# Kernel tuning notes

Measured on AMD Instinct MI355X. Metric: run time of the kernel, lower is better.

The kernel has to match this reference:

```python
"""Hybrid bidirectional encoder trunk: DEPTH pre-norm residual layers, each with one
parallel-head-group token mixer (differential attention | LongNet-style dilated
sliding-window attention | multi-head latent attention) followed by a gated MLP with
a centred depthwise convolution, then a final RMSNorm.

Inputs : x (BATCH, SEQ, D_MODEL) float32 plus per-layer parameters stacked on a
         leading DEPTH axis.
Output : (BATCH, SEQ, D_MODEL).
"""
import math
import jax, jax.numpy as jnp
from jax import lax
import numpy as np

D_MODEL = 1024
BATCH = 16
SEQ = 2048
DEPTH = 4

D_MIX = D_MODEL
A_HEADS = 4
A_QK_DIM = 32
A_V_DIM = 64
B_HEADS = 4
B_DIM = 64
B_CONFIGS = ((128, 1), (512, 4), (2048, 16))
B_BLOCK = 64
C_HEADS = 8
C_NOPE = 64
C_ROPE = 32
C_V = 64
C_Q_RANK = 256
C_KV_RANK = 128
ROPE_BASE = 10000.0
D_FF = 2816
CONV_W = 3
Q_BLOCK = 128
EPS = 1e-6
NEG = -1e30

A_Q_COLS = A_HEADS * 2 * A_QK_DIM
A_K_COLS = A_HEADS * 2 * A_QK_DIM
A_V_COLS = A_HEADS * A_V_DIM
B_COLS = B_HEADS * B_DIM
IN_SPLITS = (A_Q_COLS, A_K_COLS, A_V_COLS, B_COLS, B_COLS, B_COLS,
             C_Q_RANK, C_KV_RANK, C_ROPE)
N_IN = sum(IN_SPLITS)


def _alibi_slopes():
    n = A_HEADS + B_HEADS
    s = (2.0 ** (-8.0 * np.arange(1, n + 1) / n)).astype(np.float32)
    return jnp.asarray(s[0::2]), jnp.asarray(s[1::2])


def _rmsnorm(x, g):
    xf = x.astype(jnp.float32)
    y = xf * lax.rsqrt(jnp.mean(xf * xf, axis=-1, keepdims=True) + EPS)
    return (y * g.astype(jnp.float32)).astype(x.dtype)


def _heads(t, n_heads):
    b, s, _ = t.shape
    return t.reshape(b, s, n_heads, -1).transpose(0, 2, 1, 3)


def _merge_heads(t):
    b, h, s, d = t.shape
    return t.transpose(0, 2, 1, 3).reshape(b, s, h * d)


def _rope(t, cos, sin):
    half = t.shape[-1] // 2
    t1 = t[..., :half].astype(jnp.float32)
    t2 = t[..., half:].astype(jnp.float32)
    return jnp.concatenate([t1 * cos - t2 * sin, t2 * cos + t1 * sin], axis=-1).astype(t.dtype)


def _sweep_queries(block_fn, qs):
    b, h, s, _ = qs[0].shape
    nq = s // Q_BLOCK
    blocks = tuple(q.reshape(b, h, nq, Q_BLOCK, q.shape[-1]).transpose(2, 0, 1, 3, 4) for q in qs)
    out = lax.map(lambda a: block_fn(a[0], *a[1]), (jnp.arange(nq), blocks))
    return out.transpose(1, 2, 0, 3, 4).reshape(b, h, s, -1)


def _diff_attention(q1, q2, k1, k2, v, lam, slopes):
    s_len = k1.shape[2]
    scale = A_QK_DIM ** -0.5
    kpos = jnp.arange(s_len)

    def block(i, qb1, qb2):
        qpos = i * Q_BLOCK + jnp.arange(Q_BLOCK)
        dist = jnp.abs(qpos[:, None] - kpos[None, :]).astype(jnp.float32)
        bias = -slopes[:, None, None] * dist
        s1 = jnp.einsum('bhqd,bhkd->bhqk', qb1, k1).astype(jnp.float32) * scale + bias
        s2 = jnp.einsum('bhqd,bhkd->bhqk', qb2, k2).astype(jnp.float32) * scale + bias
        p = jax.nn.softmax(s1, axis=-1) - lam * jax.nn.softmax(s2, axis=-1)
        return jnp.einsum('bhqk,bhkd->bhqd', p.astype(v.dtype), v)

    return _sweep_queries(block, (q1, q2))


def _dilated_branch(q, k, v, window, dil, slopes):
    """Each query t attends to t + dil*j, |j| <= window/(2*dil), keys gathered by stride.
    Returns the branch output (B,H,S,D) and its log softmax denominator (B,H,S)."""
    b, h, s_len, d = q.shape
    half = window // (2 * dil)
    L = s_len // dil
    nb = -(-L // B_BLOCK)
    lp = nb * B_BLOCK
    scale = d ** -0.5

    def to_sub(t):
        t = t.reshape(b, h, L, dil, d).transpose(0, 1, 3, 2, 4)
        return jnp.pad(t, ((0, 0), (0, 0), (0, 0), (0, lp - L), (0, 0)))

    def band(t):
        tb = t.reshape(b, h, dil, nb, B_BLOCK, d)
        tb = jnp.pad(tb, ((0, 0), (0, 0), (0, 0), (1, 1), (0, 0), (0, 0)))
        return jnp.concatenate([tb[:, :, :, :-2], tb[:, :, :, 1:-1], tb[:, :, :, 2:]], axis=4)

    qb = to_sub(q).reshape(b, h, dil, nb, B_BLOCK, d)
    kb = band(to_sub(k))
    vb = band(to_sub(v))
    sc = jnp.einsum('bhrnqd,bhrnkd->bhrnqk', qb, kb).astype(jnp.float32) * scale
    a_idx = jnp.arange(B_BLOCK)
    c_idx = jnp.arange(3 * B_BLOCK)
    rel = c_idx[None, :] - B_BLOCK - a_idx[:, None]
    kidx = (jnp.arange(nb)[:, None, None] - 1) * B_BLOCK + c_idx[None, None, :]
    valid = (jnp.abs(rel) <= half)[None] & (kidx >= 0) & (kidx < L)
    dist = (dil * jnp.abs(rel)).astype(jnp.float32)
    bias = -slopes[:, None, None, None, None] * dist
    sc = jnp.where(valid, sc + bias, NEG)
    m = jnp.max(sc, axis=-1, keepdims=True)
    p = jnp.exp(sc - m)
    den = jnp.sum(p, axis=-1, keepdims=True)
    o = jnp.einsum('bhrnqk,bhrnkd->bhrnqd', (p / den).astype(v.dtype), vb)
    lse = (m + jnp.log(den))[..., 0]
    o = o.reshape(b, h, dil, lp, d)[:, :, :, :L].transpose(0, 1, 3, 2, 4).reshape(b, h, s_len, d)
    lse = lse.reshape(b, h, dil, lp)[:, :, :, :L].transpose(0, 1, 3, 2).reshape(b, h, s_len)
    return o, lse


def _dilated_attention(q, k, v, slopes):
    outs, lses = [], []
    for window, dil in B_CONFIGS:
        o, lse = _dilated_branch(q, k, v, window, dil, slopes)
        outs.append(o)
        lses.append(lse)
    w = jax.nn.softmax(jnp.stack(lses, axis=0), axis=0)
    o = jnp.sum(w[..., None] * jnp.stack(outs, axis=0).astype(jnp.float32), axis=0)
    return o.astype(q.dtype)


def _mla_attention(q_nope, q_rope, k_nope, k_rope, v):
    scale = (C_NOPE + C_ROPE) ** -0.5

    def block(i, qn, qr):
        s = (jnp.einsum('bhqd,bhkd->bhqk', qn, k_nope)
             + jnp.einsum('bhqr,bkr->bhqk', qr, k_rope)).astype(jnp.float32) * scale
        p = jax.nn.softmax(s, axis=-1)
        return jnp.einsum('bhqk,bhkd->bhqd', p.astype(v.dtype), v)

    return _sweep_queries(block, (q_nope, q_rope))


def setup_inputs(seed: int = 0) -> dict:
    key = jax.random.key(seed)
    ks = jax.random.split(key, 20)
    f32 = jnp.float32

    def nrm(k, shape, scale):
        return jax.random.normal(k, shape, f32) * scale

    def gain(k, shape):
        return 1.0 + 0.01 * jax.random.normal(k, shape, f32)

    return {
        "x": jax.random.normal(ks[0], (BATCH, SEQ, D_MODEL), f32),
        "w_in": nrm(ks[1], (DEPTH, D_MODEL, N_IN), D_MODEL ** -0.5),
        "g_attn": gain(ks[2], (DEPTH, D_MODEL)),
        "a_lq1": nrm(ks[3], (DEPTH, A_QK_DIM), 0.1),
        "a_lk1": nrm(ks[4], (DEPTH, A_QK_DIM), 0.1),
        "a_lq2": nrm(ks[5], (DEPTH, A_QK_DIM), 0.1),
        "a_lk2": nrm(ks[6], (DEPTH, A_QK_DIM), 0.1),
        "a_subln": gain(ks[7], (DEPTH, A_V_DIM)),
        "c_g_q": gain(ks[8], (DEPTH, C_Q_RANK)),
        "c_w_uq": nrm(ks[9], (DEPTH, C_Q_RANK, C_HEADS * (C_NOPE + C_ROPE)), C_Q_RANK ** -0.5),
        "c_g_kv": gain(ks[10], (DEPTH, C_KV_RANK)),
        "c_w_ukv": nrm(ks[11], (DEPTH, C_KV_RANK, C_HEADS * (C_NOPE + C_V)), C_KV_RANK ** -0.5),
        "w_out": nrm(ks[12], (DEPTH, D_MIX, D_MODEL), D_MIX ** -0.5),
        "g_ffn": gain(ks[13], (DEPTH, D_MODEL)),
        "w_up": nrm(ks[14], (DEPTH, D_MODEL, 2 * D_FF), D_MODEL ** -0.5),
        "conv_w": nrm(ks[15], (DEPTH, CONV_W, 2 * D_FF), CONV_W ** -0.5),
        "conv_b": nrm(ks[16], (DEPTH, 2 * D_FF), 0.01),
        "w_down": nrm(ks[17], (DEPTH, D_FF, D_MODEL), D_FF ** -0.5),
        "g_final": gain(ks[18], (D_MODEL,)),
    }


def reference(x, w_in, g_attn, a_lq1, a_lk1, a_lq2, a_lk2, a_subln, c_g_q, c_w_uq,
              c_g_kv, c_w_ukv, w_out, g_ffn, w_up, conv_w, conv_b, w_down, g_final):
    b, s_len, _ = x.shape
    slopes_a, slopes_b = _alibi_slopes()
    pos = jnp.arange(s_len, dtype=jnp.float32)
    inv_freq = ROPE_BASE ** (-jnp.arange(0, C_ROPE, 2, dtype=jnp.float32) / C_ROPE)
    ang = pos[:, None] * inv_freq[None, :]
    cos, sin = jnp.cos(ang), jnp.sin(ang)
    split_idx = [int(i) for i in np.cumsum(IN_SPLITS)[:-1]]

    for l in range(DEPTH):
        h = _rmsnorm(x, g_attn[l])
        proj = h @ w_in[l]
        a_q, a_k, a_v, b_q, b_k, b_v, c_q, c_kv, c_kr = jnp.split(proj, split_idx, axis=-1)

        a_q = a_q.reshape(b, s_len, A_HEADS, 2, A_QK_DIM).transpose(0, 2, 3, 1, 4)
        a_k = a_k.reshape(b, s_len, A_HEADS, 2, A_QK_DIM).transpose(0, 2, 3, 1, 4)
        lam_init = 0.8 - 0.6 * math.exp(-0.3 * l)
        lam = (jnp.exp(jnp.sum(a_lq1[l].astype(jnp.float32) * a_lk1[l].astype(jnp.float32)))
               - jnp.exp(jnp.sum(a_lq2[l].astype(jnp.float32) * a_lk2[l].astype(jnp.float32)))
               + lam_init)
        a_o = _diff_attention(a_q[:, :, 0], a_q[:, :, 1], a_k[:, :, 0], a_k[:, :, 1],
                              _heads(a_v, A_HEADS), lam, slopes_a)
        a_o = _rmsnorm(a_o, a_subln[l]) * (1.0 - lam_init)
        a_out = _merge_heads(a_o)

        b_o = _dilated_attention(_heads(b_q, B_HEADS), _heads(b_k, B_HEADS),
                                 _heads(b_v, B_HEADS), slopes_b)
        b_out = _merge_heads(b_o)

        cq = _rmsnorm(c_q, c_g_q[l]) @ c_w_uq[l]
        cq = cq.reshape(b, s_len, C_HEADS, C_NOPE + C_ROPE)
        q_nope = cq[..., :C_NOPE].transpose(0, 2, 1, 3)
        q_rope = _rope(cq[..., C_NOPE:], cos[:, None, :], sin[:, None, :]).transpose(0, 2, 1, 3)
        ckv = (_rmsnorm(c_kv, c_g_kv[l]) @ c_w_ukv[l]).reshape(b, s_len, C_HEADS, C_NOPE + C_V)
        k_nope = ckv[..., :C_NOPE].transpose(0, 2, 1, 3)
        c_v = ckv[..., C_NOPE:].transpose(0, 2, 1, 3)
        k_rope = _rope(c_kr, cos, sin)
        c_out = _merge_heads(_mla_attention(q_nope, q_rope, k_nope, k_rope, c_v))

        mix = jnp.concatenate([a_out, b_out, c_out], axis=-1)
        x = x + mix @ w_out[l]

        h = _rmsnorm(x, g_ffn[l])
        u = h @ w_up[l]
        up = jnp.pad(u, ((0, 0), (1, 1), (0, 0)))
        cw = conv_w[l]
        u = up[:, :-2] * cw[0] + up[:, 1:-1] * cw[1] + up[:, 2:] * cw[2] + conv_b[l]
        gate, val = u[..., :D_FF], u[..., D_FF:]
        x = x + (jax.nn.silu(gate) * val) @ w_down[l]

    return _rmsnorm(x, g_final)
```

## Files before the change

### kernel.hip

```cpp
#include <hip/hip_runtime.h>
#include <hip/hip_cooperative_groups.h>
#include <cstdint>
#include <cstdio>
namespace cg = cooperative_groups;

#define LAS __attribute__((address_space(3)))
typedef unsigned short bf16_t;
typedef short bf16x8 __attribute__((ext_vector_type(8)));
typedef short s16x4 __attribute__((ext_vector_type(4)));
typedef float f32x4 __attribute__((ext_vector_type(4)));
typedef float f32x2 __attribute__((ext_vector_type(2)));
typedef float f32x16 __attribute__((ext_vector_type(16)));
typedef unsigned u32x4 __attribute__((ext_vector_type(4)));
typedef unsigned u32x2 __attribute__((ext_vector_type(2)));
typedef __bf16 bf16x2_t __attribute__((ext_vector_type(2)));

constexpr int T_TOK = 32768, SEQ = 2048, DM = 1024, DEPTH = 4;
constexpr int NPROJ = 2048, NIN = 1952, DFF = 2816, NUP = 5632;
constexpr int NCQ = 768, NCKV = 1024;
constexpr float EPS = 1e-6f;
constexpr float LOG2E = 1.4426950408889634f;

constexpr size_t MiB = 1u << 20;
constexpr size_t WS_LAM = 512 * 1024;
constexpr size_t WS_COS = 576 * 1024, WS_SIN = 704 * 1024;
constexpr size_t WS_W = 1 * MiB;
constexpr size_t W_IN = 0, W_OUT = W_IN + (size_t)NPROJ * DM * 2, W_UP = W_OUT + (size_t)DM * DM * 2, W_DOWN = W_UP + (size_t)NUP * DM * 2,
                 W_UQ = W_DOWN + (size_t)DM * DFF * 2, W_UKV = W_UQ + (size_t)NCQ * 256 * 2, W_LAYER = W_UKV + (size_t)NCKV * 128 * 2;
static_assert(W_LAYER * DEPTH <= 93 * MiB, "weights");
constexpr size_t WS_XB = 94 * MiB, WS_PROJ = 158 * MiB, WS_CQ = 286 * MiB, WS_CKV = 334 * MiB, WS_MIX = 398 * MiB;
constexpr size_t WS_SSQA = 462 * MiB, WS_SSQB = 464 * MiB, WS_SSQQ = 466 * MiB, WS_SSQKV = 467 * MiB, WS_END = 468 * MiB;
constexpr size_t WS_ACT = 158 * MiB, WS_UBND = 334 * MiB;
static_assert(WS_ACT + (size_t)T_TOK * DFF * 2 <= WS_UBND && WS_UBND + (size_t)512 * 4 * NUP * 2 <= WS_MIX, "overlay");

constexpr int LDS_BYTES = 147456;
#ifndef MK_SKIP
#define MK_SKIP 0
#endif

struct Params {
    const float* x; const float* w_in; const float* g_attn; const float* a_lq1; const float* a_lk1; const float* a_lq2; const float* a_lk2;
    const float* a_subln; const float* c_g_q; const float* c_w_uq; const float* c_g_kv; const float* c_w_ukv; const float* w_out; const float* g_ffn;
    const float* w_up; const float* conv_w; const float* conv_b; const float* w_down; const float* g_final;
    float* out; unsigned char* ws;
};

__device__ __forceinline__ unsigned cvtpk(float lo, float hi) { f32x2 v = {lo, hi}; bf16x2_t b = __builtin_convertvector(v, bf16x2_t); return __builtin_bit_cast(unsigned, b); }
__device__ __forceinline__ float bf2f(unsigned short b) { return __uint_as_float((unsigned)b << 16); }
__device__ __forceinline__ float wave_sum(float v) {
#pragma unroll
    for (int o = 1; o < 64; o <<= 1) v += __shfl_xor(v, o);
    return v;
}
__device__ __forceinline__ float ld_agent(const float* p) { return __hip_atomic_load(p, __ATOMIC_RELAXED, __HIP_MEMORY_SCOPE_AGENT); }
template <int NS> __device__ __forceinline__ float ssq_sum(const float* p) {
    float t = 0.f;
#pragma unroll
    for (int i = 0; i < NS / 4; ++i) { const f32x4 v = *(const f32x4*)(p + 4 * i); t += (v[0] + v[1]) + (v[2] + v[3]); }
    return t;
}
__device__ __forceinline__ float fast_exp2(float x) { return __builtin_amdgcn_exp2f(x); }
__device__ __forceinline__ float fast_rcp(float x) { return __builtin_amdgcn_rcpf(x); }

namespace pg8 {
constexpr int BM = 256, BK = 64, HALF = 128, HTB = HALF * BK * 2, STAGE_BYTES = 8 * HTB, NXCD = 8, WGM = 8;
__host__ __device__ __forceinline__ int lds_byte(int r, int c) { const int st = (r >> 4) * 2 + (c >> 5), rr = r & 15, cc = c & 31, ob = rr * 64 + cc * 2; return st * 1024 + (ob ^ (((ob >> 9) & 1) << 5)); }
__host__ __device__ __forceinline__ void stage_rc(int b, int& R, int& C) { const int st = b / 1024, sb = b % 1024, swz = sb ^ (((sb >> 9) & 1) << 5); R = (st >> 1) * 16 + swz / 64; C = (st & 1) * 32 + (swz % 64) / 2; }
__host__ __device__ __forceinline__ int perm32(int rho) { const int n = rho >> 4, i = rho & 15; return 8 * (i >> 2) + 4 * n + (i & 3); }
struct Unit { int pm, pn; };
struct Gemm { const bf16_t* A; const bf16_t* Bt; int M, N, K, lda; };
struct StaticOrder {
    int nM, nN, nwg, G, c;
    __device__ void init(int M, int N, int G_, int c_) { nM = M / BM; nN = N / BM; nwg = nM * nN; G = G_; c = c_; }
    __device__ bool next(int i, Unit& u) const {
        const long L = (long)i * G + c; if (L >= nwg) return false;
        int wgid = (int)L; { const int q = nwg / NXCD, r = nwg % NXCD, xcd = wgid % NXCD, off = wgid / NXCD; wgid = (xcd < r ? xcd * (q + 1) : r * (q + 1) + (xcd - r) * q) + off; }
        const int nig = WGM * nN, gid = wgid / nig, fm = gid * WGM, gsz = (nM - fm) < WGM ? (nM - fm) : WGM;
        u.pm = fm + ((wgid % nig) % gsz); u.pn = (wgid % nig) / gsz; return true;
    }
};

template <class Epi>
__device__ __forceinline__ void gemm_phase(LAS unsigned char* lds, const Gemm g, const Epi& E) {
    int tid = threadIdx.x; asm volatile("" : "+v"(tid));
    const int wid = __builtin_amdgcn_readfirstlane(tid >> 6), lane = tid & 63, wr = wid >> 2, wc = wid & 3, fr = lane & 15, fq = lane >> 4;
    int K = g.K, lda = g.lda; asm volatile("" : "+s"(K), "+s"(lda));
    const int nt = K / BK;
    StaticOrder S; S.init(g.M, g.N, (int)gridDim.x, (int)blockIdx.x);
    unsigned voffA[2], voffB[2];
#pragma unroll
    for (int i = 0; i < 2; ++i) { int R, C; stage_rc(tid * 16 + i * 8192, R, C); const int Rb = Epi::PERM ? ((R & ~31) + perm32(R & 31)) : R;
        voffA[i] = (unsigned)(R * lda + C) * 2u; voffB[i] = (unsigned)(Rb * K + C) * 2u; }
    const size_t kstep = (size_t)(BK * 2);
    const size_t hstepA = (size_t)HALF * lda * 2, hstepB = (size_t)HALF * K * 2;
    const size_t tstepA = 2 * hstepA, tstepB = 2 * hstepB;
    const unsigned ldsw = (unsigned)wid * 1024u;
    const int aoff = lds_byte(wr * 64 + fr, fq * 8), boff = lds_byte(wc * 32 + fr, fq * 8);
#define PG8_SA(b, h) (((b) * 2 + (h)) * HTB)
#define PG8_SB(b, h) ((4 + (b) * 2 + (h)) * HTB)
#define PG8_STAGE(bufoff, gbase, voff) do { _Pragma("unroll") for (int _i = 0; _i < 2; ++_i) \
        __builtin_amdgcn_global_load_lds((const unsigned*)((const char*)(gbase) + (voff)[_i]), (LAS unsigned*)(lds + (bufoff) + ldsw + _i * 8192), 16, 0, 0); } while (0)
#define PG8_LDA(dst, b, h) do { _Pragma("unroll") for (int m = 0; m < 4; ++m) _Pragma("unroll") for (int k = 0; k < 2; ++k) dst[m][k] = *(const LAS bf16x8*)(lds + PG8_SA(b, h) + aoff + m * 2048 + k * 1024); } while (0)
#define PG8_LDB(dst, b, h) do { _Pragma("unroll") for (int n = 0; n < 2; ++n) _Pragma("unroll") for (int k = 0; k < 2; ++k) dst[n][k] = *(const LAS bf16x8*)(lds + PG8_SB(b, h) + boff + n * 2048 + k * 1024); } while (0)
#define PG8_MMA(ai, bj, At, Bt) do { __builtin_amdgcn_s_setprio(1); _Pragma("unroll") for (int m = 0; m < 4; ++m) _Pragma("unroll") for (int n = 0; n < 2; ++n) _Pragma("unroll") for (int k = 0; k < 2; ++k) \
        acc[ai][bj][m][n] = __builtin_amdgcn_mfma_f32_16x16x32_bf16(Bt[n][k], At[m][k], acc[ai][bj][m][n], 0, 0, 0); __builtin_amdgcn_s_setprio(0); } while (0)
#define PG8_WAIT_V(n) asm volatile("s_waitcnt vmcnt(" #n ")" ::: "memory")
#define PG8_WAIT_L(n) asm volatile("s_waitcnt lgkmcnt(" #n ")" ::: "memory")
#define PG8_BAR __builtin_amdgcn_s_barrier()
#define PG8_SCHED __builtin_amdgcn_sched_barrier(0)
    Unit cur, nxt; int ui = 0;
    if (!S.next(0, cur)) return;
    f32x4 acc[2][2][4][2];
#pragma unroll
    for (int a = 0; a < 2; ++a)
#pragma unroll
        for (int b = 0; b < 2; ++b)
#pragma unroll
            for (int m = 0; m < 4; ++m)
#pragma unroll
                for (int n = 0; n < 2; ++n) acc[a][b][m][n] = (f32x4){0.f, 0.f, 0.f, 0.f};
    bf16x8 At[4][2], B0[2][2], B1[2][2];
    const char* cA = (const char*)g.A + (size_t)cur.pm * tstepA; const char* cB = (const char*)g.Bt + (size_t)cur.pn * tstepB;
    PG8_STAGE(PG8_SB(0, 0), cB, voffB); PG8_STAGE(PG8_SB(0, 1), cB + hstepB, voffB); PG8_STAGE(PG8_SA(0, 0), cA, voffA); PG8_STAGE(PG8_SA(0, 1), cA + hstepA, voffA);
    if (wr == 1) PG8_BAR;
    PG8_WAIT_V(2); PG8_BAR;
    PG8_STAGE(PG8_SB(1, 0), cB + kstep, voffB); PG8_STAGE(PG8_SA(1, 0), cA + kstep, voffA); PG8_STAGE(PG8_SB(1, 1), cB + hstepB + kstep, voffB);
    PG8_WAIT_V(6); PG8_BAR;
    for (;;) {
        const bool has_next = S.next(ui + 1, nxt);
        const char* nA = has_next ? (const char*)g.A + (size_t)nxt.pm * tstepA : cA; const char* nB = has_next ? (const char*)g.Bt + (size_t)nxt.pn * tstepB : cB;
        for (int t = 0; t < nt; t += 2) {
            const bool last = (t == nt - 2);
            const char* a1 = cA + (size_t)(t + 1) * kstep;
            const char* a2 = last ? nA : cA + (size_t)(t + 2) * kstep; const char* b2 = last ? nB : cB + (size_t)(t + 2) * kstep;
            const char* a3 = a2 + kstep; const char* b3 = b2 + kstep;
            PG8_LDB(B0, 0, 0); PG8_LDB(B1, 0, 1); PG8_SCHED; PG8_LDA(At, 0, 0); PG8_STAGE(PG8_SA(1, 1), a1 + hstepA, voffA);
            PG8_WAIT_V(8); PG8_WAIT_L(0); PG8_BAR; PG8_MMA(0, 0, At, B0); PG8_MMA(0, 1, At, B1); PG8_BAR; PG8_SCHED;
            PG8_LDA(At, 0, 1); PG8_STAGE(PG8_SB(0, 0), b2, voffB); PG8_STAGE(PG8_SB(0, 1), b2 + hstepB, voffB); PG8_STAGE(PG8_SA(0, 0), a2, voffA);
            PG8_WAIT_V(8); PG8_WAIT_L(0); PG8_BAR; PG8_MMA(1, 0, At, B0); PG8_MMA(1, 1, At, B1); PG8_BAR; PG8_SCHED;
            PG8_LDB(B0, 1, 0); PG8_LDB(B1, 1, 1); PG8_SCHED; PG8_LDA(At, 1, 0); PG8_STAGE(PG8_SA(0, 1), a2 + hstepA, voffA);
            PG8_WAIT_V(8); PG8_WAIT_L(0); PG8_BAR; PG8_MMA(0, 0, At, B0); PG8_MMA(0, 1, At, B1); PG8_BAR; PG8_SCHED;
            PG8_LDA(At, 1, 1); PG8_STAGE(PG8_SB(1, 0), b3, voffB); PG8_STAGE(PG8_SB(1, 1), b3 + hstepB, voffB); PG8_STAGE(PG8_SA(1, 0), a3, voffA);
            PG8_WAIT_V(8); PG8_WAIT_L(0); PG8_BAR; PG8_MMA(1, 0, At, B0); PG8_MMA(1, 1, At, B1); PG8_BAR; PG8_SCHED;
        }
        if (wr == 0) PG8_BAR;
        E(acc, cur, wr, wc, fr, fq);
        if (!has_next) break;
#pragma unroll
        for (int a = 0; a < 2; ++a)
#pragma unroll
            for (int b = 0; b < 2; ++b)
#pragma unroll
                for (int m = 0; m < 4; ++m)
#pragma unroll
                    for (int n = 0; n < 2; ++n) acc[a][b][m][n] = (f32x4){0.f, 0.f, 0.f, 0.f};
        cur = nxt; cA = nA; cB = nB; ++ui;
        if (wr == 1) PG8_BAR;
    }
    PG8_WAIT_V(0);
    PG8_BAR;
#undef PG8_SA
#undef PG8_SB
#undef PG8_STAGE
#undef PG8_LDA
#undef PG8_LDB
#undef PG8_MMA
#undef PG8_WAIT_V
#undef PG8_WAIT_L
#undef PG8_BAR
#undef PG8_SCHED
}
}
using pg8::Unit;
typedef f32x4 (&AccRef)[2][2][4][2];

__device__ __forceinline__ void rope8(f32x4& v0, f32x4& v1, const float* cosr, const float* sinr, int fq) {
    const int j0 = 8 * (fq & 1);
    const f32x4 c0 = *(const f32x4*)(cosr + j0), c1 = *(const f32x4*)(cosr + j0 + 4), s0 = *(const f32x4*)(sinr + j0), s1 = *(const f32x4*)(sinr + j0 + 4);
    const float sg = (fq < 2) ? -1.f : 1.f;
#pragma unroll
    for (int i = 0; i < 4; ++i) {
        const float p0 = __shfl_xor(v0[i], 32), p1 = __shfl_xor(v1[i], 32);
        v0[i] = v0[i] * c0[i] + sg * p0 * s0[i]; v1[i] = v1[i] * c1[i] + sg * p1 * s1[i];
    }
}

struct EpiProj {
    static constexpr bool PERM = true;
    bf16_t* O; const float* ssqx; float* ssqq; float* ssqkv; const float* cost; const float* sint;
    __device__ __forceinline__ void operator()(AccRef acc, const Unit& u, int wr, int wc, int fr, int fq) const {
// ... 223 lines not shown
                if (MODE != 0) {
                    if (mp) asm volatile("" ::: "memory");
                    const LAS float* tp = tab + (kt * 64 + hf * 32 + 4 * hi - qpos + 2047);
#pragma unroll
                    for (int r = 0; r < 16; ++r) { s0[r] = s0[r] * c + tp[(r & 3) + 8 * (r >> 2)]; rm = fmaxf(rm, s0[r]); }
                } else {
#pragma unroll
                    for (int r = 0; r < 16; ++r) { s0[r] *= c; rm = fmaxf(rm, s0[r]); }
                }
                rm = xmax(rm);
                const float mn = fmaxf(mrun[mp], rm);
                if (__any(mn > mrun[mp])) {
                    const float al = fast_exp2(mrun[mp] - mn); lrun[mp] *= al;
#pragma unroll
                    for (int r = 0; r < 16; ++r) { o[mp][0][r] *= al; o[mp][1][r] *= al; }
                    mrun[mp] = mn;
                }
                float ls = 0.f;
#pragma unroll
                for (int r = 0; r < 16; ++r) { s0[r] = fast_exp2(s0[r] - mn); ls += s0[r]; }
                lrun[mp] += ls;
                u32x4 w;
                w.x = cvtpk(s0[0], s0[1]); w.y = cvtpk(s0[2], s0[3]); w.z = cvtpk(s0[4], s0[5]); w.w = cvtpk(s0[6], s0[7]); pw[mp][0] = __builtin_bit_cast(bf16x8, w);
                w.x = cvtpk(s0[8], s0[9]); w.y = cvtpk(s0[10], s0[11]); w.z = cvtpk(s0[12], s0[13]); w.w = cvtpk(s0[14], s0[15]); pw[mp][1] = __builtin_bit_cast(bf16x8, w);
            }
#pragma unroll
            for (int dv = 0; dv < 2; ++dv)
#pragma unroll
                for (int k2 = 0; k2 < 2; ++k2) {
                    const int ks = 2 * hf + k2;
                    const s16x4 lo = vtr(vb + dv * 4096 + ks * 1024), hh = vtr(vb + dv * 4096 + ks * 1024 + 512);
                    const bf16x8 vf = (bf16x8){lo[0], lo[1], lo[2], lo[3], hh[0], hh[1], hh[2], hh[3]};
#pragma unroll
                    for (int mp = 0; mp < NMAP; ++mp) o[mp][dv] = __builtin_amdgcn_mfma_f32_32x32x16_bf16(vf, pw[mp][k2], o[mp][dv], 0, 0, 0);
                }
        }
        if (kt + 1 < kt1) AT_LSTORE(buf ^ 1);
        __syncthreads();
    }
#undef AT_GLOAD
#undef AT_LSTORE
    bf16_t* orow = mix + (rowbase + qpos) * DM + ocol + 4 * hi;
    if (MODE != 1) {
        const float inv = 1.f / xsum(lrun[0]);
#pragma unroll
        for (int d = 0; d < 2; ++d)
#pragma unroll
            for (int g = 0; g < 4; ++g) {
                u32x2 w; w.x = cvtpk(o[0][d][4 * g] * inv, o[0][d][4 * g + 1] * inv); w.y = cvtpk(o[0][d][4 * g + 2] * inv, o[0][d][4 * g + 3] * inv);
                *(u32x2*)(orow + 32 * d + 8 * g) = w;
            }
    } else {
        const float lam = __hip_atomic_load((const float*)(P.ws + WS_LAM) + layer, __ATOMIC_RELAXED, __HIP_MEMORY_SCOPE_AGENT);
        const float lam_init = 0.8f - 0.6f * expf(-0.3f * (float)layer);
        const float i1 = 1.f / xsum(lrun[0]), i2 = lam / xsum(lrun[NMAP - 1]);
        float ss = 0.f;
#pragma unroll
        for (int d = 0; d < 2; ++d)
#pragma unroll
            for (int r = 0; r < 16; ++r) { const float v = o[0][d][r] * i1 - o[NMAP - 1][d][r] * i2; o[0][d][r] = v; ss += v * v; }
        ss = xsum(ss);
        const float sc = rsqrtf(ss * (1.0f / 64.0f) + EPS) * (1.f - lam_init);
        const float* gn = P.a_subln + layer * 64 + 4 * hi;
#pragma unroll
        for (int d = 0; d < 2; ++d)
#pragma unroll
            for (int g = 0; g < 4; ++g) {
                const f32x4 gv = *(const f32x4*)(gn + 32 * d + 8 * g);
                u32x2 w; w.x = cvtpk(o[0][d][4 * g] * sc * gv[0], o[0][d][4 * g + 1] * sc * gv[1]); w.y = cvtpk(o[0][d][4 * g + 2] * sc * gv[2], o[0][d][4 * g + 3] * sc * gv[3]);
                *(u32x2*)(orow + 32 * d + 8 * g) = w;
            }
    }
}

__device__ __forceinline__ void transpose_item(const float* W, int K, int Nsrc, const float* g, bf16_t* WT, int n0_dst, int n0_src, int k0, LAS float* scr, int lane) {
#pragma unroll 8
    for (int i = 0; i < 32; ++i) { const int kk = 2 * i + (lane >> 5);
        float v = 0.f; if (n0_src >= 0) { v = W[(size_t)(k0 + kk) * Nsrc + n0_src + (lane & 31)]; if (g) v *= g[k0 + kk]; }
        scr[kk * 33 + (lane & 31)] = v; }
    asm volatile("s_waitcnt lgkmcnt(0)" ::: "memory");
    const int c = lane & 7;
#pragma unroll
    for (int j = 0; j < 4; ++j) { const int n = (lane >> 3) + 8 * j; const LAS float* s = scr + (8 * c) * 33 + n;
        u32x4 o; o.x = cvtpk(s[0 * 33], s[1 * 33]); o.y = cvtpk(s[2 * 33], s[3 * 33]); o.z = cvtpk(s[4 * 33], s[5 * 33]); o.w = cvtpk(s[6 * 33], s[7 * 33]);
        *(u32x4*)(WT + (size_t)(n0_dst + n) * K + k0 + 8 * c) = o; }
    asm volatile("s_waitcnt lgkmcnt(0)" ::: "memory");
}

__device__ __forceinline__ void zero_f32(float* p, int n) { for (int i = blockIdx.x * 512 + threadIdx.x; i < n; i += gridDim.x * 512) p[i] = 0.f; }

__device__ __forceinline__ void prologue(const Params& P, LAS unsigned char* lds) {
    const int tid = threadIdx.x, lane = tid & 63, wave = tid >> 6;
    const int gw = blockIdx.x * 8 + wave, NGW = gridDim.x * 8;
    LAS float* scr = (LAS float*)(lds + wave * 16384);
    constexpr int I_IN = 16 * 64, I_OUT = 16 * 32, I_UP = 16 * 176, I_DN = 44 * 32, I_UQ = 4 * 24, I_UKV = 2 * 32, I_L = I_IN + I_OUT + I_UP + I_DN + I_UQ + I_UKV;
    for (int it = gw; it < I_L * DEPTH; it += NGW) {
        const int l = it / I_L; int r = it % I_L;
        unsigned char* wl = P.ws + WS_W + (size_t)l * W_LAYER;
        if (r < I_IN) { const int kb = r / 64, nb = r % 64; transpose_item(P.w_in + (size_t)l * DM * NIN, DM, NIN, P.g_attn + l * DM, (bf16_t*)(wl + W_IN), nb * 32, nb < 61 ? nb * 32 : -1, kb * 64, scr, lane); continue; } r -= I_IN;
        if (r < I_OUT) { const int kb = r / 32, nb = r % 32; transpose_item(P.w_out + (size_t)l * DM * DM, DM, DM, nullptr, (bf16_t*)(wl + W_OUT), nb * 32, nb * 32, kb * 64, scr, lane); continue; } r -= I_OUT;
        if (r < I_UP) { const int kb = r / 176, nb = r % 176; const int nd = nb * 32, pn = nd >> 8, wi = nd & 255, src = (wi >> 7) * DFF + pn * 128 + (wi & 127);
            transpose_item(P.w_up + (size_t)l * DM * NUP, DM, NUP, P.g_ffn + l * DM, (bf16_t*)(wl + W_UP), nd, src, kb * 64, scr, lane); continue; } r -= I_UP;
        if (r < I_DN) { const int kb = r / 32, nb = r % 32; transpose_item(P.w_down + (size_t)l * DFF * DM, DFF, DM, nullptr, (bf16_t*)(wl + W_DOWN), nb * 32, nb * 32, kb * 64, scr, lane); continue; } r -= I_DN;
        if (r < I_UQ) { const int kb = r / 24, nb = r % 24; transpose_item(P.c_w_uq + (size_t)l * 256 * NCQ, 256, NCQ, P.c_g_q + l * 256, (bf16_t*)(wl + W_UQ), nb * 32, nb * 32, kb * 64, scr, lane); continue; } r -= I_UQ;
        { const int kb = r / 32, nb = r % 32; transpose_item(P.c_w_ukv + (size_t)l * 128 * NCKV, 128, NCKV, P.c_g_kv + l * 128, (bf16_t*)(wl + W_UKV), nb * 32, nb * 32, kb * 64, scr, lane); }
    }
    float* ssqA = (float*)(P.ws + WS_SSQA); bf16_t* xb = (bf16_t*)(P.ws + WS_XB);
    for (int m = gw; m < T_TOK; m += NGW) {
        const f32x4* xr = (const f32x4*)(P.x + (size_t)m * DM) + lane; f32x4* orow = (f32x4*)(P.out + (size_t)m * DM) + lane; u32x2* brow = (u32x2*)(xb + (size_t)m * DM) + lane;
        float s = 0.f;
#pragma unroll
        for (int j = 0; j < 4; ++j) { const f32x4 v = xr[64 * j]; orow[64 * j] = v; u32x2 w; w.x = cvtpk(v[0], v[1]); w.y = cvtpk(v[2], v[3]); brow[64 * j] = w; s += (v[0] * v[0] + v[1] * v[1]) + (v[2] * v[2] + v[3] * v[3]); }
        s = wave_sum(s);
        if (lane < 16) ssqA[(size_t)m * 16 + lane] = lane ? 0.f : s;
    }
    float* cost = (float*)(P.ws + WS_COS); float* sint = (float*)(P.ws + WS_SIN);
    for (int i = blockIdx.x * 512 + tid; i < SEQ * 16; i += gridDim.x * 512) {
        const int pos = i >> 4, j = i & 15; const float inv = exp2f(-(float)j * (13.287712379549449f / 16.0f)); const float ang = (float)pos * inv;
        cost[i] = cosf(ang); sint[i] = sinf(ang);
    }
    if (blockIdx.x == 0 && tid < DEPTH) {
        float d1 = 0.f, d2 = 0.f;
        for (int j = 0; j < 32; ++j) { d1 += P.a_lq1[tid * 32 + j] * P.a_lk1[tid * 32 + j]; d2 += P.a_lq2[tid * 32 + j] * P.a_lk2[tid * 32 + j]; }
        ((float*)(P.ws + WS_LAM))[tid] = expf(d1) - expf(d2) + (0.8f - 0.6f * expf(-0.3f * (float)tid));
    }
}

__device__ __forceinline__ void ffn_fixup(const Params& P, int layer) {
    const bf16_t* UB = (const bf16_t*)(P.ws + WS_UBND); bf16_t* ACT = (bf16_t*)(P.ws + WS_ACT);
    const float* cw = P.conv_w + (size_t)layer * 3 * NUP; const float* cb = P.conv_b + (size_t)layer * NUP;
    constexpr int CG = DFF / 8;
    for (int it = blockIdx.x * 512 + threadIdx.x; it < 512 * 2 * CG; it += gridDim.x * 512) {
        const int cgi = it % CG, e = (it / CG) & 1, chunk = it / (2 * CG), col = cgi * 8;
        const bf16_t *up, *mid, *dn; bool zu = false, zd = false;
        if (e == 0) { zu = (chunk % 32) == 0; up = UB + ((size_t)(zu ? chunk : chunk - 1) * 4 + 3) * NUP; mid = UB + ((size_t)chunk * 4 + 0) * NUP; dn = UB + ((size_t)chunk * 4 + 1) * NUP; }
        else { zd = (chunk % 32) == 31; up = UB + ((size_t)chunk * 4 + 2) * NUP; mid = UB + ((size_t)chunk * 4 + 3) * NUP; dn = UB + ((size_t)(zd ? chunk : chunk + 1) * 4 + 0) * NUP; }
        const float fu = zu ? 0.f : 1.f, fd = zd ? 0.f : 1.f;
        float res[8];
        bf16_t ug[8], mg[8], dg[8], uv[8], mv[8], dv[8];
        *(u32x4*)ug = *(const u32x4*)(up + col); *(u32x4*)mg = *(const u32x4*)(mid + col); *(u32x4*)dg = *(const u32x4*)(dn + col);
        *(u32x4*)uv = *(const u32x4*)(up + DFF + col); *(u32x4*)mv = *(const u32x4*)(mid + DFF + col); *(u32x4*)dv = *(const u32x4*)(dn + DFF + col);
#pragma unroll
        for (int k = 0; k < 8; ++k) {
            const int cg_ = col + k, cv_ = DFF + col + k;
            const float gt = cw[cg_] * bf2f(ug[k]) * fu + cw[NUP + cg_] * bf2f(mg[k]) + cw[2 * NUP + cg_] * bf2f(dg[k]) * fd + cb[cg_];
            const float vl = cw[cv_] * bf2f(uv[k]) * fu + cw[NUP + cv_] * bf2f(mv[k]) + cw[2 * NUP + cv_] * bf2f(dv[k]) * fd + cb[cv_];
            res[k] = gt * fast_rcp(1.f + fast_exp2(-LOG2E * gt)) * vl;
        }
        u32x4 w; w.x = cvtpk(res[0], res[1]); w.y = cvtpk(res[2], res[3]); w.z = cvtpk(res[4], res[5]); w.w = cvtpk(res[6], res[7]);
        *(u32x4*)(ACT + (size_t)(chunk * 64 + (e ? 63 : 0)) * DFF + col) = w;
    }
}

__global__ void __launch_bounds__(512, 2) fwd_megakernel(Params P) {
    extern __shared__ __attribute__((aligned(16))) unsigned char lds_raw[];
    LAS unsigned char* lds = (LAS unsigned char*)lds_raw;
    cg::grid_group grid = cg::this_grid();
#define GRID_SYNC() do { asm volatile("s_waitcnt vmcnt(0) lgkmcnt(0)" ::: "memory"); __syncthreads(); grid.sync(); \
        __builtin_amdgcn_fence(__ATOMIC_ACQUIRE, "agent"); asm volatile("s_waitcnt vmcnt(0)" ::: "memory"); } while (0)
    unsigned char* ws = P.ws;
    float* ssqA = (float*)(ws + WS_SSQA); float* ssqB = (float*)(ws + WS_SSQB); float* ssqQ = (float*)(ws + WS_SSQQ); float* ssqKV = (float*)(ws + WS_SSQKV);
    const float* cost = (const float*)(ws + WS_COS); const float* sint = (const float*)(ws + WS_SIN);
    bf16_t* xb = (bf16_t*)(ws + WS_XB); bf16_t* proj = (bf16_t*)(ws + WS_PROJ); bf16_t* cq = (bf16_t*)(ws + WS_CQ); bf16_t* ckv = (bf16_t*)(ws + WS_CKV);
    bf16_t* mix = (bf16_t*)(ws + WS_MIX); bf16_t* act = (bf16_t*)(ws + WS_ACT); bf16_t* ubnd = (bf16_t*)(ws + WS_UBND);

    prologue(P, lds);
    GRID_SYNC();
    for (int l = 0; l < DEPTH; ++l) {
        const unsigned char* wl = ws + WS_W + (size_t)l * W_LAYER;
#if !(MK_SKIP & 1)
        { pg8::Gemm g{xb, (const bf16_t*)(wl + W_IN), T_TOK, NPROJ, DM, DM}; EpiProj E{proj, ssqA, ssqQ, ssqKV, cost, sint}; pg8::gemm_phase(lds, g, E); }
#endif
        GRID_SYNC();
#if !(MK_SKIP & 2)
        { pg8::Gemm g{proj + 1536, (const bf16_t*)(wl + W_UQ), T_TOK, NCQ, 256, NPROJ}; EpiMla<true, 8> E{cq, NCQ, ssqQ, 1.0f / 256.0f, cost, sint}; pg8::gemm_phase(lds, g, E); }
        { pg8::Gemm g{proj + 1792, (const bf16_t*)(wl + W_UKV), T_TOK, NCKV, 128, NPROJ}; EpiMla<false, 4> E{ckv, NCKV, ssqKV, 1.0f / 128.0f, cost, sint}; pg8::gemm_phase(lds, g, E); }
#endif
#if !(MK_SKIP & 4)
        for (int u = blockIdx.x; u < 1024; u += gridDim.x) {
            if (u < 512) { attn_unit<1>(lds, P, l, u >> 5, (u >> 3) & 3, u & 7); }
            else { const int v = u - 512; int qb = v & 7; if (v >= 256) qb = (qb + 4) & 7; attn_unit<2>(lds, P, l, (v >> 5) & 15, (v >> 3) & 3, qb); }
        }
#endif
        GRID_SYNC();
#if !(MK_SKIP & 8)
        for (int u = blockIdx.x; u < 1024; u += gridDim.x) attn_unit<0>(lds, P, l, u >> 6, (u >> 3) & 7, u & 7);
#endif
        GRID_SYNC();
#if !(MK_SKIP & 16)
        { pg8::Gemm g{mix, (const bf16_t*)(wl + W_OUT), T_TOK, DM, DM, DM}; EpiResid E{P.out, xb, ssqB}; pg8::gemm_phase(lds, g, E); }
#endif
        GRID_SYNC();
#if !(MK_SKIP & 32)
        { pg8::Gemm g{xb, (const bf16_t*)(wl + W_UP), T_TOK, NUP, DM, DM}; EpiUp E{act, ubnd, ssqB, P.conv_w + (size_t)l * 3 * NUP, P.conv_b + (size_t)l * NUP}; pg8::gemm_phase(lds, g, E); }
#endif
        GRID_SYNC();
        ffn_fixup(P, l);
        GRID_SYNC();
#if !(MK_SKIP & 64)
        { pg8::Gemm g{act, (const bf16_t*)(wl + W_DOWN), T_TOK, DM, DFF, DFF}; EpiResid E{P.out, xb, ssqA}; pg8::gemm_phase(lds, g, E); }
#endif
        GRID_SYNC();
    }
    for (int i = blockIdx.x * 512 + threadIdx.x; i < T_TOK * (DM / 4); i += gridDim.x * 512) {
        const int row = i >> 8, c4 = i & 255;
        const float rs = rsqrtf(ssq_sum<16>(ssqA + (size_t)row * 16) * (1.0f / DM) + EPS);
        f32x4 v = ((f32x4*)P.out)[i]; const f32x4 gv = ((const f32x4*)P.g_final)[c4];
        v = v * rs * gv; ((f32x4*)P.out)[i] = v;
    }
}

extern "C" void kernel_launch(void* const* d_in, const int* in_sizes, int n_in, void* d_out, int out_size, void* d_ws, size_t ws_size, hipStream_t stream) {
    static int grid_blocks = 0;
    if (!grid_blocks) {
        if (n_in != 19 || ws_size < WS_END) { fprintf(stderr, "kernel_launch: unexpected n_in %d / ws %zu\n", n_in, ws_size); grid_blocks = -1; return; }
        int dev = 0, cus = 0, per_cu = 0;
        hipGetDevice(&dev);
        hipDeviceGetAttribute(&cus, hipDeviceAttributeMultiprocessorCount, dev);
        hipFuncSetAttribute((const void*)fwd_megakernel, hipFuncAttributeMaxDynamicSharedMemorySize, LDS_BYTES);
        hipOccupancyMaxActiveBlocksPerMultiprocessor(&per_cu, (const void*)fwd_megakernel, 512, LDS_BYTES);
        if (per_cu < 1) { fprintf(stderr, "kernel_launch: occupancy query says %d blocks/CU\n", per_cu); per_cu = 1; }
        grid_blocks = cus * per_cu;
    }
    if (grid_blocks < 0) return;
    Params p{};
    const float** f = (const float**)&p;
    for (int i = 0; i < 19; ++i) f[i] = (const float*)d_in[i];
    p.out = (float*)d_out; p.ws = (unsigned char*)d_ws;
    void* args[] = {&p};
    hipError_t e = hipLaunchCooperativeKernel((const void*)fwd_megakernel, dim3(grid_blocks), dim3(512), args, LDS_BYTES, stream);
    if (e != hipSuccess) fprintf(stderr, "cooperative launch failed: %s (grid %d)\n", hipGetErrorString(e), grid_blocks);
}
```

Measured before the change: 7.756 ms.

## Replace cooperative grid.sync with hierarchical per-XCD atomic barrier

Swaps the cooperative-groups grid barrier between phases for a custom two-level barrier: blocks first sync through a per-XCD counter and generation word, then one leader per XCD syncs on a top-level counter. The aim is to cut cross-die atomic traffic and barrier latency across the many grid-wide syncs per layer. The barrier state lives in the workspace and is cleared with a memset before each launch, and a timeout escape was added. Several duplication macros (MK_DUP_*) are also added, but they default to off and only serve for experiments.

```diff
diff --git a/kernel.hip b/kernel.hip
--- a/kernel.hip
+++ b/kernel.hip
@@ -22,6 +22,7 @@
 constexpr float LOG2E = 1.4426950408889634f;
 
 constexpr size_t MiB = 1u << 20;
+constexpr size_t WS_BAR = 0, WS_BAR_BYTES = 16384;
 constexpr size_t WS_LAM = 512 * 1024;
 constexpr size_t WS_COS = 576 * 1024, WS_SIN = 704 * 1024;
 constexpr size_t WS_W = 1 * MiB;
@@ -36,6 +37,24 @@
 constexpr int LDS_BYTES = 147456;
 #ifndef MK_SKIP
 #define MK_SKIP 0
+#endif
+#ifndef MK_DUP_PRO
+#define MK_DUP_PRO 1
+#endif
+#ifndef MK_DUP_SYNC
+#define MK_DUP_SYNC 1
+#endif
+#ifndef MK_DUP_UP
+#define MK_DUP_UP 1
+#endif
+#ifndef MK_DUP_IN
+#define MK_DUP_IN 1
+#endif
+#ifndef MK_DUP_AB
+#define MK_DUP_AB 1
+#endif
+#ifndef MK_DUP_C
+#define MK_DUP_C 1
 #endif
 
 struct Params {
@@ -565,55 +584,141 @@
     }
 }
 
+
+#define XB_TMO      128
+#define XB_XCNT(j)  (256  + 64 * (j))
+#define XB_XSUB(j)  (1280 + 64 * (j))
+#define XB_XGEN(j)  (2304 + 64 * (j))
+#define XB_TOP      3328
+#define XB_TOPGEN   3392
+#define XCD_BAR_WORDS 3456
+#define XB_SPIN_CAP (1u << 22)
+__device__ __forceinline__ unsigned xb_ld(unsigned* p)              { return __hip_atomic_load(p, __ATOMIC_RELAXED, __HIP_MEMORY_SCOPE_AGENT); }
+__device__ __forceinline__ unsigned xb_add(unsigned* p, unsigned v) { return __hip_atomic_fetch_add(p, v, __ATOMIC_RELAXED, __HIP_MEMORY_SCOPE_AGENT); }
+__device__ __forceinline__ unsigned xb_xcc_id() { return (unsigned)__builtin_amdgcn_s_getreg((3 << 11) | 20) & 0xFu; }
+#define XB_SPIN(cond, bar) do { unsigned _sp = 0; while (cond) { __builtin_amdgcn_s_sleep(1); \
+    if ((++_sp & 255u) == 0u) { if (xb_ld(&(bar)[XB_TMO])) break; if (_sp > XB_SPIN_CAP) { atomicAdd(&(bar)[XB_TMO], 1u); break; } } } } while (0)
+struct XcdBarrier { unsigned* bar; unsigned x; volatile LAS unsigned* st; };
+__device__ __forceinline__ XcdBarrier xcd_barrier_post(unsigned* bar, volatile LAS unsigned* st) {
+    XcdBarrier b; b.bar = bar; b.x = xb_xcc_id(); b.st = st;
+    if (threadIdx.x == 0) (void)xb_add(&bar[XB_XCNT(b.x)], 1u);
+    return b;
+}
+__device__ __forceinline__ void xcd_barrier_complete(unsigned* bar, unsigned x, unsigned& nloc, unsigned& nx) {
+    const unsigned G = gridDim.x * gridDim.y * gridDim.z;
+    unsigned sum, cnt, mine, sp = 0u;
+    for (;;) {
+        sum = 0u; cnt = 0u; mine = 0u;
+#pragma unroll
+        for (unsigned j = 0; j < 16; ++j) { const unsigned c = xb_ld(&bar[XB_XCNT(j)]); sum += c; cnt += (c > 0u) ? 1u : 0u; mine = (j == x) ? c : mine; }
+        if (sum == G) break;
+        __builtin_amdgcn_s_sleep(1);
+        if ((++sp & 255u) == 0u) { if (xb_ld(&bar[XB_TMO])) break; if (sp > XB_SPIN_CAP) { atomicAdd(&bar[XB_TMO], 1u); break; } }
+    }
+    nloc = mine > 0u ? mine : 1u; nx = cnt > 0u ? cnt : 1u;
+}
+__device__ __forceinline__ void xcd_barrier(const XcdBarrier& b) {
+    asm volatile("s_waitcnt vmcnt(0)" ::: "memory");
+    __syncthreads();
+    if (threadIdx.x == 0) {
+        unsigned* bar = b.bar;
+        __builtin_amdgcn_s_waitcnt(0);
+        unsigned nloc = b.st[0], nx = b.st[1];
+        if (nloc == 0u) { xcd_barrier_complete(bar, b.x, nloc, nx); b.st[0] = nloc; b.st[1] = nx; }
+        const unsigned old = xb_add(&bar[XB_XSUB(b.x)], 1u);
+        const unsigned gen = old / nloc;
+        if (old + 1u == (gen + 1u) * nloc) {
+            __builtin_amdgcn_fence(__ATOMIC_RELEASE, "agent");
+            asm volatile("s_waitcnt vmcnt(0)" ::: "memory");
+            const unsigned og = xb_add(&bar[XB_TOP], 1u);
+            const unsigned tg = og / nx;
+            if (og + 1u == (tg + 1u) * nx) xb_add(&bar[XB_TOPGEN], 1u);
+            else XB_SPIN(xb_ld(&bar[XB_TOPGEN]) == tg, bar);
+            __builtin_amdgcn_fence(__ATOMIC_ACQUIRE, "agent");
+            xb_add(&bar[XB_XGEN(b.x)], 1u);
+            asm volatile("s_waitcnt vmcnt(0)" ::: "memory");
+        } else {
+            XB_SPIN(xb_ld(&bar[XB_XGEN(b.x)]) == gen, bar);
+            __builtin_amdgcn_fence(__ATOMIC_ACQUIRE, "agent");
+            asm volatile("s_waitcnt vmcnt(0)" ::: "memory");
+        }
+    }
+    __syncthreads();
+}
+
 __global__ void __launch_bounds__(512, 2) fwd_megakernel(Params P) {
     extern __shared__ __attribute__((aligned(16))) unsigned char lds_raw[];
     LAS unsigned char* lds = (LAS unsigned char*)lds_raw;
     cg::grid_group grid = cg::this_grid();
 #define GRID_SYNC() do { asm volatile("s_waitcnt vmcnt(0) lgkmcnt(0)" ::: "memory"); __syncthreads(); grid.sync(); \
-        __builtin_amdgcn_fence(__ATOMIC_ACQUIRE, "agent"); asm volatile("s_waitcnt vmcnt(0)" ::: "memory"); } while (0)
+        __builtin_amdgcn_fence(__ATOMIC_ACQUIRE, "agent"); asm volatile("s_waitcnt vmcnt(0)" ::: "memory"); GRID_SYNC2(); } while (0)
+#if MK_DUP_SYNC > 1
+#define GRID_SYNC2() do { grid.sync(); __builtin_amdgcn_fence(__ATOMIC_ACQUIRE, "agent"); asm volatile("s_waitcnt vmcnt(0)" ::: "memory"); } while (0)
+#else
+#define GRID_SYNC2() do {} while (0)
+#endif
     unsigned char* ws = P.ws;
     float* ssqA = (float*)(ws + WS_SSQA); float* ssqB = (float*)(ws + WS_SSQB); float* ssqQ = (float*)(ws + WS_SSQQ); float* ssqKV = (float*)(ws + WS_SSQKV);
     const float* cost = (const float*)(ws + WS_COS); const float* sint = (const float*)(ws + WS_SIN);
     bf16_t* xb = (bf16_t*)(ws + WS_XB); bf16_t* proj = (bf16_t*)(ws + WS_PROJ); bf16_t* cq = (bf16_t*)(ws + WS_CQ); bf16_t* ckv = (bf16_t*)(ws + WS_CKV);
     bf16_t* mix = (bf16_t*)(ws + WS_MIX); bf16_t* act = (bf16_t*)(ws + WS_ACT); bf16_t* ubnd = (bf16_t*)(ws + WS_UBND);
 
+    volatile LAS unsigned* bst = (volatile LAS unsigned*)(lds + 131072 + 64);
+    if (threadIdx.x < 2) bst[threadIdx.x] = 0u;
+    __syncthreads();
+    const XcdBarrier xbar = xcd_barrier_post((unsigned*)(ws + WS_BAR), bst);
     prologue(P, lds);
+#if MK_DUP_PRO > 1
+    volatile LAS unsigned* bst = (volatile LAS unsigned*)(lds + 131072 + 64);
+    if (threadIdx.x < 2) bst[threadIdx.x] = 0u;
+    __syncthreads();
+    const XcdBarrier xbar = xcd_barrier_post((unsigned*)(ws + WS_BAR), bst);
+    prologue(P, lds);
+#endif
     GRID_SYNC();
     for (int l = 0; l < DEPTH; ++l) {
         const unsigned char* wl = ws + WS_W + (size_t)l * W_LAYER;
 #if !(MK_SKIP & 1)
         { pg8::Gemm g{xb, (const bf16_t*)(wl + W_IN), T_TOK, NPROJ, DM, DM}; EpiProj E{proj, ssqA, ssqQ, ssqKV, cost, sint}; pg8::gemm_phase(lds, g, E); }
-#endif
-        GRID_SYNC();
+#if MK_DUP_IN > 1
+        { pg8::Gemm g{xb, (const bf16_t*)(wl + W_IN), T_TOK, NPROJ, DM, DM}; EpiProj E{proj, ssqA, ssqQ, ssqKV, cost, sint}; pg8::gemm_phase(lds, g, E); }
+#endif
+#endif
+        xcd_barrier(xbar);
 #if !(MK_SKIP & 2)
         { pg8::Gemm g{proj + 1536, (const bf16_t*)(wl + W_UQ), T_TOK, NCQ, 256, NPROJ}; EpiMla<true, 8> E{cq, NCQ, ssqQ, 1.0f / 256.0f, cost, sint}; pg8::gemm_phase(lds, g, E); }
         { pg8::Gemm g{proj + 1792, (const bf16_t*)(wl + W_UKV), T_TOK, NCKV, 128, NPROJ}; EpiMla<false, 4> E{ckv, NCKV, ssqKV, 1.0f / 128.0f, cost, sint}; pg8::gemm_phase(lds, g, E); }
 #endif
 #if !(MK_SKIP & 4)
+        for (int rep_ = 0; rep_ < MK_DUP_AB; ++rep_)
         for (int u = blockIdx.x; u < 1024; u += gridDim.x) {
             if (u < 512) { attn_unit<1>(lds, P, l, u >> 5, (u >> 3) & 3, u & 7); }
             else { const int v = u - 512; int qb = v & 7; if (v >= 256) qb = (qb + 4) & 7; attn_unit<2>(lds, P, l, (v >> 5) & 15, (v >> 3) & 3, qb); }
         }
 #endif
-        GRID_SYNC();
+        xcd_barrier(xbar);
 #if !(MK_SKIP & 8)
+        for (int rep_ = 0; rep_ < MK_DUP_C; ++rep_)
         for (int u = blockIdx.x; u < 1024; u += gridDim.x) attn_unit<0>(lds, P, l, u >> 6, (u >> 3) & 7, u & 7);
 #endif
-        GRID_SYNC();
+        xcd_barrier(xbar);
 #if !(MK_SKIP & 16)
         { pg8::Gemm g{mix, (const bf16_t*)(wl + W_OUT), T_TOK, DM, DM, DM}; EpiResid E{P.out, xb, ssqB}; pg8::gemm_phase(lds, g, E); }
 #endif
-        GRID_SYNC();
+        xcd_barrier(xbar);
 #if !(MK_SKIP & 32)
         { pg8::Gemm g{xb, (const bf16_t*)(wl + W_UP), T_TOK, NUP, DM, DM}; EpiUp E{act, ubnd, ssqB, P.conv_w + (size_t)l * 3 * NUP, P.conv_b + (size_t)l * NUP}; pg8::gemm_phase(lds, g, E); }
-#endif
-        GRID_SYNC();
+#if MK_DUP_UP > 1
+        { pg8::Gemm g{xb, (const bf16_t*)(wl + W_UP), T_TOK, NUP, DM, DM}; EpiUp E{act, ubnd, ssqB, P.conv_w + (size_t)l * 3 * NUP, P.conv_b + (size_t)l * NUP}; pg8::gemm_phase(lds, g, E); }
+#endif
+#endif
+        xcd_barrier(xbar);
         ffn_fixup(P, l);
-        GRID_SYNC();
+        xcd_barrier(xbar);
 #if !(MK_SKIP & 64)
         { pg8::Gemm g{act, (const bf16_t*)(wl + W_DOWN), T_TOK, DM, DFF, DFF}; EpiResid E{P.out, xb, ssqA}; pg8::gemm_phase(lds, g, E); }
 #endif
-        GRID_SYNC();
+        xcd_barrier(xbar);
     }
     for (int i = blockIdx.x * 512 + threadIdx.x; i < T_TOK * (DM / 4); i += gridDim.x * 512) {
         const int row = i >> 8, c4 = i & 255;
@@ -640,6 +745,7 @@
     const float** f = (const float**)&p;
     for (int i = 0; i < 19; ++i) f[i] = (const float*)d_in[i];
     p.out = (float*)d_out; p.ws = (unsigned char*)d_ws;
+    (void)hipMemsetAsync((char*)d_ws + WS_BAR, 0, WS_BAR_BYTES, stream);
     void* args[] = {&p};
     hipError_t e = hipLaunchCooperativeKernel((const void*)fwd_megakernel, dim3(grid_blocks), dim3(512), args, LDS_BYTES, stream);
     if (e != hipSuccess) fprintf(stderr, "cooperative launch failed: %s (grid %d)\n", hipGetErrorString(e), grid_blocks);
```

Result: faster. 7.031 ms (-9.3%).
